# Performance work log

Measured on AMD Instinct MI355X. Metric: run time of the kernel, lower is better.

## Reference

```python
import math
import jax
import jax.numpy as jnp
from jax import lax
import numpy as np

D_MODEL = 1024
BATCH = 32
SEQ = 2048
DEPTH = 2

CHUNK = 64
Q_BLOCK = 128
ROPE_THETA = 10000.0
NORM_EPS = 1e-6

DA_HEADS = 4
DA_QK_DIM = 64
DA_V_DIM = 2 * DA_QK_DIM
DA_WIDTH = DA_HEADS * DA_V_DIM

HG_HEADS = 4
HG_DIM = 128
HG_WIDTH = HG_HEADS * HG_DIM

RW_HEADS = 8
RW_DIM = 64
RW_WIDTH = RW_HEADS * RW_DIM
RW_DECAY_LORA = 64
RW_A_LORA = 64
RW_V_LORA = 32
RW_GATE_LORA = 128
RW_GN_EPS = 64e-5
RW_COLS = (RW_WIDTH, RW_WIDTH, RW_WIDTH, RW_DECAY_LORA, RW_A_LORA, RW_GATE_LORA)
RW_SHIFT_WIDTH = sum(RW_COLS)
RW_SPLIT_IDX = tuple(np.cumsum(RW_COLS)[:-1].tolist())

N_BRANCHES = 3
FFN_HIDDEN = -(-8 * D_MODEL // (3 * 256)) * 256
ADA_WIDTH = 6 * D_MODEL

COL_SIZES = (
    2 * DA_HEADS * DA_QK_DIM, 2 * DA_HEADS * DA_QK_DIM, DA_WIDTH,
    HG_WIDTH, HG_WIDTH, HG_WIDTH, HG_WIDTH,
    RW_SHIFT_WIDTH,
    N_BRANCHES * D_MODEL,
)
IN_COLS = sum(COL_SIZES)
SPLIT_IDX = tuple(np.cumsum(COL_SIZES)[:-1].tolist())


def rms_norm(x, w, eps=NORM_EPS):
    xf = x.astype(jnp.float32)
    y = xf * lax.rsqrt(jnp.mean(xf * xf, axis=-1, keepdims=True) + eps)
    return (y * w.astype(jnp.float32)).astype(x.dtype)


def rope_tables(positions):
    inv_freq = ROPE_THETA ** (-jnp.arange(0, DA_QK_DIM, 2, dtype=jnp.float32) / DA_QK_DIM)
    ang = positions.astype(jnp.float32)[..., None] * inv_freq
    return jnp.cos(ang), jnp.sin(ang)


def apply_rope(x, cos, sin):
    cos = cos[:, :, None, None, :]
    sin = sin[:, :, None, None, :]
    x1, x2 = jnp.split(x, 2, axis=-1)
    return jnp.concatenate([x1 * cos - x2 * sin, x2 * cos + x1 * sin], axis=-1)


def diff_attention(q, k, v, cos, sin, lam_vecs, subln_w, layer_idx):
    Bn, Sn = q.shape[0], q.shape[1]
    q = apply_rope(q.reshape(Bn, Sn, DA_HEADS, 2, DA_QK_DIM).astype(jnp.float32), cos, sin) * (DA_QK_DIM ** -0.5)
    k = apply_rope(k.reshape(Bn, Sn, DA_HEADS, 2, DA_QK_DIM).astype(jnp.float32), cos, sin)
    v = v.reshape(Bn, Sn, DA_HEADS, DA_V_DIM).astype(jnp.float32)
    lam_init = 0.8 - 0.6 * math.exp(-0.3 * layer_idx)
    lv = lam_vecs.astype(jnp.float32)
    lam = jnp.exp(jnp.sum(lv[0] * lv[1])) - jnp.exp(jnp.sum(lv[2] * lv[3])) + lam_init
    outs = []
    for blk in range(Sn // Q_BLOCK):
        start = blk * Q_BLOCK
        end = start + Q_BLOCK
        s = jnp.einsum('bqhme,bkhme->bhmqk', q[:, start:end], k[:, :end])
        q_chunk = (start + jnp.arange(Q_BLOCK)) // CHUNK
        k_chunk = jnp.arange(end) // CHUNK
        allowed = k_chunk[None, :] <= q_chunk[:, None]
        p = jax.nn.softmax(jnp.where(allowed, s, -jnp.inf), axis=-1)
        pd = p[:, :, 0] - lam * p[:, :, 1]
        outs.append(jnp.einsum('bhqk,bkhd->bqhd', pd, v[:, :end]))
    o = jnp.concatenate(outs, axis=1)
    o = rms_norm(o, subln_w) * (1.0 - lam_init)
    return o.reshape(Bn, Sn, DA_WIDTH)


def hgrn2(f_pre, i_in, q_in, g_in, lb, norm_w):
    Bn, Sn = f_pre.shape[0], f_pre.shape[1]
    nc = Sn // CHUNK
    z = f_pre.astype(jnp.float32)
    lb = lb.astype(jnp.float32)
    log_f = jnp.logaddexp(jnp.log(lb), jnp.log1p(-lb) + jax.nn.log_sigmoid(z))
    key = (1.0 - lb) * jax.nn.sigmoid(-z)

    def to_chunks(t):
        return t.astype(jnp.float32).reshape(Bn, nc, CHUNK, HG_HEADS, HG_DIM).transpose(1, 0, 3, 2, 4)

    causal = jnp.tril(jnp.ones((CHUNK, CHUNK), dtype=bool))

    def chunk_step(state, inp):
        qc, kc, vc, lfc = inp
        b = jnp.cumsum(lfc, axis=2)
        rel = jnp.where(causal[:, :, None], b[:, :, :, None, :] - b[:, :, None, :, :], -jnp.inf)
        scores = jnp.einsum('bhqd,bhkd,bhqkd->bhqk', qc, kc, jnp.exp(rel))
        o_intra = jnp.einsum('bhqk,bhkv->bhqv', scores, vc)
        o_inter = jnp.einsum('bhqd,bhdv->bhqv', qc * jnp.exp(b), state)
        b_last = b[:, :, -1:, :]
        new_state = jnp.exp(b_last)[:, :, 0, :, None] * state + jnp.einsum(
            'bhkd,bhkv->bhdv', kc * jnp.exp(b_last - b), vc)
        return new_state, o_intra + o_inter

    s0 = jnp.zeros((Bn, HG_HEADS, HG_DIM, HG_DIM), jnp.float32)
    _, o = lax.scan(chunk_step, s0, (to_chunks(q_in), to_chunks(key), to_chunks(i_in), to_chunks(log_f)))
    o = o.transpose(1, 0, 3, 2, 4).reshape(Bn, Sn, HG_HEADS, HG_DIM)
    g = jax.nn.silu(g_in.astype(jnp.float32)).reshape(Bn, Sn, HG_HEADS, HG_DIM)
    return (rms_norm(o, norm_w) * g).reshape(Bn, Sn, HG_WIDTH)


def rwkv7(u, mu, w0, w2, a0, a2, g2, k_k, k_a, r_k, gn_w, gn_b, v_first, v_res):
    Bn, Sn = u.shape[0], u.shape[1]
    u = u.astype(jnp.float32)
    u_prev = jnp.pad(u, ((0, 0), (1, 0), (0, 0)))[:, :-1]
    u = u + (u_prev - u) * mu
    r, k, v, w_lo, a_lo, g_lo = jnp.split(u, RW_SPLIT_IDX, axis=-1)
    w = -jax.nn.softplus(-(w0 + jnp.tanh(w_lo) @ w2)) - 0.5
    decay = jnp.exp(-jnp.exp(w))
    a = jax.nn.sigmoid(a0 + a_lo @ a2)
    g = jax.nn.sigmoid(g_lo) @ g2
    if v_res is None:
        v_first = v
    else:
        v0, v1, v2 = v_res
        v = v + (v_first - v) * jax.nn.sigmoid(v0 + (v @ v1) @ v2)

    def heads(t):
        return t.reshape(Bn, Sn, RW_HEADS, RW_DIM)

    kk = heads(k * k_k)
    kk = kk * lax.rsqrt(jnp.maximum(jnp.sum(kk * kk, axis=-1, keepdims=True), 1e-24))
    k = k * (1.0 + (a - 1.0) * k_a)
    r_h, k_h, v_h, w_h, a_h = heads(r), heads(k), heads(v), heads(decay), heads(a)

    def step(state, inp):
        r_t, w_t, k_t, v_t, kk_t, a_t = inp
        sa = jnp.einsum('bhvk,bhk->bhv', state, -kk_t)
        state = (state * w_t[:, :, None, :] + sa[..., None] * (kk_t * a_t)[:, :, None, :]
                 + v_t[..., None] * k_t[:, :, None, :])
        return state, jnp.einsum('bhvk,bhk->bhv', state, r_t)

    s0 = jnp.zeros((Bn, RW_HEADS, RW_DIM, RW_DIM), jnp.float32)
    xs = tuple(t.transpose(1, 0, 2, 3) for t in (r_h, w_h, k_h, v_h, kk, a_h))
    _, o = lax.scan(step, s0, xs)
    o = o.transpose(1, 0, 2, 3)
    mean = jnp.mean(o, axis=-1, keepdims=True)
    var = jnp.mean(jnp.square(o - mean), axis=-1, keepdims=True)
    o = (o - mean) * lax.rsqrt(var + RW_GN_EPS) * gn_w.reshape(RW_HEADS, RW_DIM) + gn_b.reshape(RW_HEADS, RW_DIM)
    o = o + jnp.sum(r_h * k_h * r_k, axis=-1, keepdims=True) * v_h
    return o.reshape(Bn, Sn, RW_WIDTH) * g, v_first


def setup_inputs(seed: int = 0) -> dict:
    key = jax.random.key(seed)
    keys = jax.random.split(key, 40)
    counter = [0]

    def nk():
        counter[0] += 1
        return keys[counter[0] - 1]

    def normal(shape, scale):
        return jax.random.normal(nk(), shape, jnp.float32) * scale

    L, D = DEPTH, D_MODEL
    x = normal((BATCH, SEQ, D), 1.0)
    c = normal((BATCH, D), 1.0)
    offset = jax.random.randint(nk(), (BATCH, 1), 0, 1024, dtype=jnp.int32)
    positions = offset + jnp.arange(SEQ, dtype=jnp.int32)[None, :]
    return {
        "x": x,
        "c": c,
        "positions": positions,
        "ada_w": normal((L, D, ADA_WIDTH), 0.5 * D ** -0.5),
        "ada_b": normal((L, ADA_WIDTH), 0.01),
        "norm_mix_w": 1.0 + normal((L, D), 0.05),
        "norm_ffn_w": 1.0 + normal((L, D), 0.05),
        "w_in": normal((L, D, IN_COLS), D ** -0.5),
        "da_lambda": normal((L, 4, DA_QK_DIM), 0.1),
        "da_subln_w": 1.0 + normal((L, DA_V_DIM), 0.05),
        "hg_lb": normal((L, HG_WIDTH), 0.5),
        "hg_norm_w": 1.0 + normal((L, HG_DIM), 0.05),
        "rw_mu": jax.random.uniform(nk(), (L, RW_SHIFT_WIDTH), jnp.float32, 0.0, 1.0),
        "rw_w0": jax.random.uniform(nk(), (L, RW_WIDTH), jnp.float32, -6.0, -1.0),
        "rw_w2": normal((L, RW_DECAY_LORA, RW_WIDTH), RW_DECAY_LORA ** -0.5),
        "rw_a0": normal((L, RW_WIDTH), 0.1),
        "rw_a2": normal((L, RW_A_LORA, RW_WIDTH), RW_A_LORA ** -0.5),
        "rw_g2": normal((L, RW_GATE_LORA, RW_WIDTH), RW_GATE_LORA ** -0.5),
        "rw_k_k": 0.85 + normal((L, RW_WIDTH), 0.05),
        "rw_k_a": 1.0 + normal((L, RW_WIDTH), 0.05),
        "rw_r_k": normal((L, RW_HEADS, RW_DIM), 0.1),
        "rw_gn_w": 1.0 + normal((L, RW_WIDTH), 0.05),
        "rw_gn_b": normal((L, RW_WIDTH), 0.01),
        "rw_v0": normal((L - 1, RW_WIDTH), 0.1),
        "rw_v1": normal((L - 1, RW_WIDTH, RW_V_LORA), RW_WIDTH ** -0.5),
        "rw_v2": normal((L - 1, RW_V_LORA, RW_WIDTH), RW_V_LORA ** -0.5),
        "w_branch_a": normal((L, DA_WIDTH, D), DA_WIDTH ** -0.5),
        "w_branch_b": normal((L, HG_WIDTH, D), HG_WIDTH ** -0.5),
        "w_branch_c": normal((L, RW_WIDTH, D), RW_WIDTH ** -0.5),
        "w_out": normal((L, D, D), D ** -0.5),
        "ffn_w_in": normal((L, D, 2 * FFN_HIDDEN), D ** -0.5),
        "ffn_w_out": normal((L, FFN_HIDDEN, D), FFN_HIDDEN ** -0.5),
        "final_norm_w": 1.0 + normal((D,), 0.05),
    }


def reference(x, c, positions, ada_w, ada_b, norm_mix_w, norm_ffn_w, w_in, da_lambda, da_subln_w,
              hg_lb, hg_norm_w, rw_mu, rw_w0, rw_w2, rw_a0, rw_a2, rw_g2, rw_k_k, rw_k_a, rw_r_k,
              rw_gn_w, rw_gn_b, rw_v0, rw_v1, rw_v2, w_branch_a, w_branch_b, w_branch_c, w_out,
              ffn_w_in, ffn_w_out, final_norm_w):
    dt = x.dtype
    cos, sin = rope_tables(positions)
    lb_all = jnp.cumsum(jax.nn.softmax(hg_lb.astype(jnp.float32), axis=0), axis=0)
    lb_all = lb_all - lb_all[0]
    c_act = jax.nn.silu(c.astype(jnp.float32))
    v_first = None
    for l in range(DEPTH):
        ada = c_act @ ada_w[l].astype(jnp.float32) + ada_b[l].astype(jnp.float32)
        shift1, scale1, gate1, shift2, scale2, gate2 = [t[:, None, :] for t in jnp.split(ada, 6, axis=-1)]

        h = rms_norm(x, norm_mix_w[l]).astype(jnp.float32) * (1.0 + scale1) + shift1
        u = h.astype(dt) @ w_in[l]
        da_q, da_k, da_v, hg_f, hg_i, hg_q, hg_g, rw_u, gates = jnp.split(u, SPLIT_IDX, axis=-1)
        o_a = diff_attention(da_q, da_k, da_v, cos, sin, da_lambda[l], da_subln_w[l], l)
        o_b = hgrn2(hg_f, hg_i, hg_q, hg_g, lb_all[l], hg_norm_w[l])
        v_res = None if l == 0 else (rw_v0[l - 1], rw_v1[l - 1], rw_v2[l - 1])
        o_c, v_first = rwkv7(rw_u, rw_mu[l], rw_w0[l], rw_w2[l], rw_a0[l], rw_a2[l], rw_g2[l],
                             rw_k_k[l], rw_k_a[l], rw_r_k[l], rw_gn_w[l], rw_gn_b[l], v_first, v_res)
        g_a, g_b, g_c = jnp.split(jax.nn.sigmoid(gates.astype(jnp.float32)), N_BRANCHES, axis=-1)
        merged = g_a * (o_a @ w_branch_a[l]) + g_b * (o_b @ w_branch_b[l]) + g_c * (o_c @ w_branch_c[l])
        mix = merged.astype(dt) @ w_out[l]
        x = x + (gate1 * mix).astype(dt)

# ... rest of the reference not shown
```

## Files before the change

### kernel.hip

```cpp
#include <hip/hip_runtime.h>
#include <hip/hip_cooperative_groups.h>
#include <stdint.h>
#include <cstdio>
namespace cg = cooperative_groups;

typedef unsigned short bf16_t;
typedef short bf16x8 __attribute__((ext_vector_type(8)));
typedef float f32x4 __attribute__((ext_vector_type(4)));
typedef float f32x2 __attribute__((ext_vector_type(2)));
#define DEV __device__ __forceinline__
#define PHASE __device__ __forceinline__

#ifndef SINGLE_LAUNCH
#define SINGLE_LAUNCH 1
#endif

constexpr int T_TOK = 65536, DM = 1024, SEQ = 2048, US = 4864, ADAW = 6144, FFH = 2816;
constexpr size_t WIN = 0, WBA = 8650752, WBB = 9175040, WBC = 9699328, WOUT = 10223616, WFI = 11272192,
                 WFO = 17039360, WLAYER = 19922944;
constexpr int SMEM_BYTES = 80896;
constexpr int NPHASE = 20;

struct Params {
  const float* x; const float* c; const int* pos;
  const float *ada_w, *ada_b, *norm_mix_w, *norm_ffn_w, *w_in, *da_lambda, *da_subln_w, *hg_lb, *hg_norm_w;
  const float *rw_mu, *rw_w0, *rw_w2, *rw_a0, *rw_a2, *rw_g2, *rw_k_k, *rw_k_a, *rw_r_k, *rw_gn_w, *rw_gn_b;
  const float *rw_v0, *rw_v1, *rw_v2, *w_br_a, *w_br_b, *w_br_c, *w_out, *ffn_w_in, *ffn_w_out, *final_norm_w;
  float* out;
  bf16_t* wt; float* ada; bf16_t* h; bf16_t* u; bf16_t* vT; bf16_t* vfirst; float* vlo; unsigned* counters;
};

DEV unsigned short f2bf(float f) { unsigned u = __float_as_uint(f); u += 0x7FFFu + ((u >> 16) & 1u); return (unsigned short)(u >> 16); }
DEV float bf2f(unsigned short h) { return __uint_as_float(((unsigned)h) << 16); }
DEV unsigned pack2(float a, float b) { return (unsigned)f2bf(a) | ((unsigned)f2bf(b) << 16); }
DEV float sigm(float x) { return 1.f / (1.f + __expf(-x)); }
DEV float lo16(unsigned v) { return __uint_as_float(v << 16); }
DEV float hi16(unsigned v) { return __uint_as_float(v & 0xFFFF0000u); }
#define UNPACK8(v, f) { f[0]=lo16(v.x); f[1]=hi16(v.x); f[2]=lo16(v.y); f[3]=hi16(v.y); f[4]=lo16(v.z); f[5]=hi16(v.z); f[6]=lo16(v.w); f[7]=hi16(v.w); }
#define PACK8(f) make_uint4(pack2(f[0],f[1]), pack2(f[2],f[3]), pack2(f[4],f[5]), pack2(f[6],f[7]))
template <int CTRL> DEV float dpp(float x) { return __int_as_float(__builtin_amdgcn_update_dpp(0, __float_as_int(x), CTRL, 0xF, 0xF, true)); }
DEV float red8_sum(float x) { x += dpp<0xB1>(x); x += dpp<0x4E>(x); x += dpp<0x141>(x); return x; }
DEV float red16_sum(float x) { x = red8_sum(x); x += dpp<0x140>(x); return x; }
DEV float red16_max(float x) { x = fmaxf(x, dpp<0xB1>(x)); x = fmaxf(x, dpp<0x4E>(x)); x = fmaxf(x, dpp<0x141>(x)); x = fmaxf(x, dpp<0x140>(x)); return x; }
DEV float wave_sum(float x) {
  x = red16_sum(x);
  const int xi = __float_as_int(x);
  return __int_as_float(__builtin_amdgcn_readlane(xi, 0)) + __int_as_float(__builtin_amdgcn_readlane(xi, 16)) +
         __int_as_float(__builtin_amdgcn_readlane(xi, 32)) + __int_as_float(__builtin_amdgcn_readlane(xi, 48));
}
DEV int opaque_tid() { int t = threadIdx.x & 255; asm volatile("" : "+v"(t)); return t; }
DEV int opaque_tid512() { int t = threadIdx.x; asm volatile("" : "+v"(t)); return t; }
DEV int vhalf() { return __builtin_amdgcn_readfirstlane((int)(threadIdx.x >> 8)); }
DEV int vblock() { return (int)blockIdx.x * 2 + vhalf(); }
DEV int vgrid() { return (int)gridDim.x * 2; }
DEV bf16x8 as_frag(uint4 v) { union { uint4 u; bf16x8 b; } c; c.u = v; return c.b; }
#define MFMA(a, b, c) __builtin_amdgcn_mfma_f32_16x16x32_bf16(a, b, c, 0, 0, 0)

template <int NT>
DEV void gemm_tile(const int tid_in, const bf16_t* A, int lda, const bf16_t* B, int ldb, int K, char* smem,
                   f32x4 (&acc)[4][NT]) {
  int tid = tid_in; asm volatile("" : "+v"(tid));
  constexpr int BN = NT * 32;
  constexpr int LS = 64;
  bf16_t* As = (bf16_t*)smem;
  bf16_t* Bs = As + 2 * 128 * LS;
  const int lane = tid & 63, wave = tid >> 6, wr = wave >> 1, wc = wave & 1;
  const int fr = lane & 15, fq = lane >> 4;
  constexpr int NB = BN * 8 / 256;
#pragma unroll
  for (int m = 0; m < 4; ++m)
#pragma unroll
    for (int n = 0; n < NT; ++n) acc[m][n] = (f32x4){0.f, 0.f, 0.f, 0.f};
  const int nk = K >> 6;
  const int lrow = tid >> 3, lcc = tid & 7;
  const bf16_t* Ap = A + (size_t)lrow * lda + ((lcc ^ (lrow & 7)) * 8);
  const bf16_t* Bp = B + (size_t)lrow * ldb + ((lcc ^ (lrow & 7)) * 8);
  const size_t a32 = (size_t)32 * lda, b32 = (size_t)32 * ldb;
  const int rofs0 = (fq ^ (fr & 7)) * 8, rofs1 = rofs0 ^ 32;
#define GT_DMA(buf, koff)                                                                                    \
  {                                                                                                          \
    bf16_t* Ad = As + (buf) * 128 * LS + tid * 8;                                                            \
    bf16_t* Bd = Bs + (buf) * BN * LS + tid * 8;                                                             \
    _Pragma("unroll") for (int i = 0; i < 4; ++i)                                                            \
      __builtin_amdgcn_global_load_lds((const unsigned*)(Ap + i * a32 + (koff)), (unsigned*)(Ad + i * 32 * LS), 16, 0, 0); \
    _Pragma("unroll") for (int i = 0; i < NB; ++i)                                                           \
      __builtin_amdgcn_global_load_lds((const unsigned*)(Bp + i * b32 + (koff)), (unsigned*)(Bd + i * 32 * LS), 16, 0, 0); \
  }
  GT_DMA(0, 0)
  asm volatile("s_waitcnt vmcnt(0)" ::: "memory");
  __syncthreads();
  for (int kt = 0; kt < nk; ++kt) {
    const int buf = kt & 1;
    if (kt + 1 < nk) GT_DMA(buf ^ 1, (kt + 1) * 64)
    const bf16_t* Ab = As + buf * 128 * LS + (wr * 64 + fr) * LS;
    const bf16_t* Bb = Bs + buf * BN * LS + (wc * (NT * 16) + fr) * LS;
#pragma unroll
    for (int ks = 0; ks < 2; ++ks) {
      const int ro = ks ? rofs1 : rofs0;
      bf16x8 af[4], bfr[NT];
#pragma unroll
      for (int m = 0; m < 4; ++m) af[m] = *(const bf16x8*)(Ab + m * 16 * LS + ro);
#pragma unroll
      for (int n = 0; n < NT; ++n) bfr[n] = *(const bf16x8*)(Bb + n * 16 * LS + ro);
#pragma unroll
      for (int m = 0; m < 4; ++m)
#pragma unroll
        for (int n = 0; n < NT; ++n) acc[m][n] = MFMA(af[m], bfr[n], acc[m][n]);
    }
    asm volatile("s_waitcnt vmcnt(0)" ::: "memory");
    __syncthreads();
  }
#undef GT_DMA
}

template <int NT>
DEV void stage_acc(const int tid, float* Cs, const f32x4 (&acc)[4][NT]) {
  constexpr int LDC = NT * 32 + 4;
  const int lane = tid & 63, wave = tid >> 6, wr = wave >> 1, wc = wave & 1, fr = lane & 15, fq = lane >> 4;
#pragma unroll
  for (int m = 0; m < 4; ++m)
#pragma unroll
    for (int n = 0; n < NT; ++n)
#pragma unroll
      for (int j = 0; j < 4; ++j) Cs[(wr * 64 + m * 16 + fq * 4 + j) * LDC + wc * (NT * 16) + n * 16 + fr] = acc[m][n][j];
}

DEV void gemm_tile256(const int tid, const bf16_t* A, int lda, const bf16_t* B, int ldb, int K, char* smem,
                      f32x4 (&acc)[8][4]) {
  bf16_t* As = (bf16_t*)smem;
  bf16_t* Bs = As + 3 * 8192;
  const int lane = tid & 63, wave = tid >> 6, wr = wave >> 1, wc = wave & 1;
  const int fr = lane & 15, fq = lane >> 4;
#pragma unroll
  for (int m = 0; m < 8; ++m)
#pragma unroll
    for (int n = 0; n < 4; ++n) acc[m][n] = (f32x4){0.f, 0.f, 0.f, 0.f};
  const int nk = K >> 5;
  const int drow = tid >> 2, dphys = tid & 3, dg = (0 - (tid >> 4)) & 3;
  const bf16_t* Ap = A + (size_t)drow * lda + ((dphys ^ dg) * 8);
  const bf16_t* Bp = B + (size_t)drow * ldb + ((dphys ^ dg) * 8);
  const size_t a64 = (size_t)64 * lda, b64 = (size_t)64 * ldb;
  const int rofs = (fq ^ ((0 - (fr >> 2)) & 3)) * 8;
#define G2_DMA(st, kk)                                                                                        \
  {                                                                                                           \
    bf16_t* Ad = As + (st) * 8192 + tid * 8;                                                                  \
    bf16_t* Bd = Bs + (st) * 4096 + tid * 8;                                                                  \
    _Pragma("unroll") for (int i = 0; i < 4; ++i)                                                             \
      __builtin_amdgcn_global_load_lds((const unsigned*)(Ap + i * a64 + (kk) * 32), (unsigned*)(Ad + i * 2048), 16, 0, 0); \
    _Pragma("unroll") for (int i = 0; i < 2; ++i)                                                             \
      __builtin_amdgcn_global_load_lds((const unsigned*)(Bp + i * b64 + (kk) * 32), (unsigned*)(Bd + i * 2048), 16, 0, 0); \
  }
  G2_DMA(0, 0)
  G2_DMA(1, 1)
  int st = 0;
  for (int kt = 0; kt < nk; ++kt) {
    if (kt + 1 < nk) asm volatile("s_waitcnt vmcnt(6)" ::: "memory");
    else asm volatile("s_waitcnt vmcnt(0)" ::: "memory");
    __builtin_amdgcn_s_barrier();
    asm volatile("" ::: "memory");
    const int s2 = (st >= 1) ? st - 1 : 2;
    const bool pf = (kt + 2 < nk);
    bf16_t* Ad = As + s2 * 8192 + tid * 8;
    bf16_t* Bd = Bs + s2 * 4096 + tid * 8;
    const bf16_t* Asrc = Ap + (kt + 2) * 32;
    const bf16_t* Bsrc = Bp + (kt + 2) * 32;
    const bf16_t* Ab = As + st * 8192 + (wr * 128 + fr) * 32 + rofs;
    const bf16_t* Bb = Bs + st * 4096 + (wc * 64 + fr) * 32 + rofs;
    bf16x8 bfr[4], af[4];
#pragma unroll
    for (int n = 0; n < 4; ++n) bfr[n] = *(const bf16x8*)(Bb + n * 512);
#pragma unroll
    for (int m = 0; m < 4; ++m) af[m] = *(const bf16x8*)(Ab + m * 512);
#pragma unroll
    for (int m = 0; m < 8; ++m) {
#pragma unroll
      for (int n = 0; n < 4; ++n) acc[m][n] = MFMA(af[m & 3], bfr[n], acc[m][n]);
      if (m + 4 < 8) af[m & 3] = *(const bf16x8*)(Ab + (m + 4) * 512);
      if (pf) {
        if (m < 4) __builtin_amdgcn_global_load_lds((const unsigned*)(Asrc + m * a64), (unsigned*)(Ad + m * 2048), 16, 0, 0);
        else if (m < 6) __builtin_amdgcn_global_load_lds((const unsigned*)(Bsrc + (m - 4) * b64), (unsigned*)(Bd + (m - 4) * 2048), 16, 0, 0);
      }
      __builtin_amdgcn_sched_barrier(0);
    }
    st = (st == 2) ? 0 : st + 1;
  }
#undef G2_DMA
  __syncthreads();
}

template <int PS>
DEV void stage_half(const int tid, float* Cs, const f32x4 (&acc)[8][4]) {
  const int lane = tid & 63, wave = tid >> 6, wr = wave >> 1, wc = wave & 1, fr = lane & 15, fq = lane >> 4;
#pragma unroll
  for (int m = 0; m < 4; ++m)
#pragma unroll
    for (int n = 0; n < 4; ++n)
#pragma unroll
      for (int j = 0; j < 4; ++j) Cs[(wr * 64 + m * 16 + fq * 4 + j) * 132 + wc * 64 + n * 16 + fr] = acc[PS * 4 + m][n][j];
}
#define RMAP(r, ps) ((((r) >> 6) << 7) + (ps) * 64 + ((r) & 63))

DEV void gemm_tile512(const int T, const bf16_t* A, int lda, const bf16_t* B, int ldb, int K, char* smem0,
                      f32x4 (&acc)[8][4]) {
  bf16_t* As = (bf16_t*)smem0;
  bf16_t* Bs = As + 3 * 8192;
  const int lane = T & 63, wave = T >> 6, wr = wave >> 2, wc = wave & 3;
  const int fr = lane & 15, fq = lane >> 4;
#pragma unroll
  for (int m = 0; m < 8; ++m)
#pragma unroll
    for (int n = 0; n < 4; ++n) acc[m][n] = (f32x4){0.f, 0.f, 0.f, 0.f};
  const int nk = K >> 5;
  const int drow = T >> 2, dphys = T & 3, dg = (0 - (T >> 4)) & 3;
  const bf16_t* Ap = A + (size_t)drow * lda + ((dphys ^ dg) * 8);
  const bf16_t* Bp = B + (size_t)drow * ldb + ((dphys ^ dg) * 8);
  const size_t a128 = (size_t)128 * lda, b128 = (size_t)128 * ldb;
  const int rofs = (fq ^ ((0 - (fr >> 2)) & 3)) * 8;
#pragma unroll
  for (int ps = 0; ps < 2; ++ps)
#pragma unroll
    for (int i = 0; i < 2; ++i) {
      __builtin_amdgcn_global_load_lds((const unsigned*)(Ap + i * a128 + ps * 32), (unsigned*)(As + ps * 8192 + T * 8 + i * 4096), 16, 0, 0);
      __builtin_amdgcn_global_load_lds((const unsigned*)(Bp + i * b128 + ps * 32), (unsigned*)(Bs + ps * 8192 + T * 8 + i * 4096), 16, 0, 0);
    }
  int st = 0;
  for (int kt = 0; kt < nk; ++kt) {
    if (kt + 1 < nk) asm volatile("s_waitcnt vmcnt(4)" ::: "memory");
    else asm volatile("s_waitcnt vmcnt(0)" ::: "memory");
    __builtin_amdgcn_s_barrier();
    asm volatile("" ::: "memory");
    const int s2 = (st >= 1) ? st - 1 : 2;
    const bool pf = (kt + 2 < nk);
    bf16_t* Ad = As + s2 * 8192 + T * 8;
    bf16_t* Bd = Bs + s2 * 8192 + T * 8;
    const bf16_t* Asrc = Ap + (kt + 2) * 32;
    const bf16_t* Bsrc = Bp + (kt + 2) * 32;
    const bf16_t* Ab = As + st * 8192 + (wr * 128 + fr) * 32 + rofs;
    const bf16_t* Bb = Bs + st * 8192 + (wc * 64 + fr) * 32 + rofs;
    bf16x8 bfr[4], af[4];
#pragma unroll
    for (int n = 0; n < 4; ++n) bfr[n] = *(const bf16x8*)(Bb + n * 512);
#pragma unroll
    for (int m = 0; m < 4; ++m) af[m] = *(const bf16x8*)(Ab + m * 512);
#pragma unroll
    for (int m = 0; m < 8; ++m) {
#pragma unroll
      for (int n = 0; n < 4; ++n) acc[m][n] = MFMA(af[m & 3], bfr[n], acc[m][n]);
      if (m + 4 < 8) af[m & 3] = *(const bf16x8*)(Ab + (m + 4) * 512);
      if (pf) {
        if (m == 1) __builtin_amdgcn_global_load_lds((const unsigned*)(Asrc), (unsigned*)(Ad), 16, 0, 0);
        else if (m == 2) __builtin_amdgcn_global_load_lds((const unsigned*)(Asrc + a128), (unsigned*)(Ad + 4096), 16, 0, 0);
        else if (m == 3) __builtin_amdgcn_global_load_lds((const unsigned*)(Bsrc), (unsigned*)(Bd), 16, 0, 0);
        else if (m == 4) __builtin_amdgcn_global_load_lds((const unsigned*)(Bsrc + b128), (unsigned*)(Bd + 4096), 16, 0, 0);
      }
      __builtin_amdgcn_sched_barrier(0);
    }
    st = (st == 2) ? 0 : st + 1;
  }
  __syncthreads();
}
template <int PS>
DEV void stage_half512(const int T, float* Cs, const f32x4 (&acc)[8][4]) {
  const int lane = T & 63, wave = T >> 6, wc = wave & 3, fr = lane & 15, fq = lane >> 4;
#pragma unroll
  for (int m = 0; m < 4; ++m)
#pragma unroll
    for (int n = 0; n < 4; ++n)
#pragma unroll
      for (int j = 0; j < 4; ++j) Cs[((wc >> 1) * 64 + m * 16 + fq * 4 + j) * 132 + (wc & 1) * 64 + n * 16 + fr] = acc[PS * 4 + m][n][j];
}
#define GROW(r, ps) (row0 + (size_t)(hf * 128 + (ps) * 64 + ((r) & 63)))
#define TNC(r) (tn * 2 + ((r) >> 6))

DEV bool tile_for(int it, int nM, int nN, int& tm, int& tn) {
  const int nx = (gridDim.x >> 3) * 2;
  const int xcd = blockIdx.x & 7, local = (blockIdx.x >> 3) * 2 + vhalf();
  const long id = ((long)it * 8 + xcd) * nx + local;
  if (local >= nx || id >= (long)nM * nN) return false;
  const int per_group = 8 * nN;
  const int g = (int)(id / per_group), r = (int)(id % per_group);
  tn = r >> 3; tm = g * 8 + (r & 7);
  return true;
}

DEV bool tile_for_real(int it, int nM, int nN, int& tm, int& tn) {
  const int nx = (gridDim.x >> 3);
  const int xcd = blockIdx.x & 7, local = (blockIdx.x >> 3);
  const long id = ((long)it * 8 + xcd) * nx + local;
  if (local >= nx || id >= (long)nM * nN) return false;
  const int per_group = 8 * nN;
  const int g = (int)(id / per_group), r = (int)(id % per_group);
  tn = r >> 3; tm = g * 8 + (r & 7);
  return true;
}

PHASE void phase_prep(const Params& p, char* smem) {
  const int tid = opaque_tid();
  const int vb = vblock(), vg = vgrid();
  if (vb == 0 && tid < 8) p.counters[tid] = 0u;
  if (vb == 0) for (int i = tid; i < 3456; i += 256) p.counters[256 + i] = 0u;
  float* tile = (float*)smem;
  const int NCONV = 2 * 4864, NADA = 192;
  for (int item0 = vb; item0 < NCONV + NADA; item0 += vg) {
    const int item = (item0 < NADA) ? (NCONV + item0) : (item0 - NADA);
    if (item < NCONV) {
      const int l = item / 4864; int r = item % 4864;
      const float* src; int K, Nsrc, nT, perm = 0; size_t dst;
      if (r < 2112) { src = p.w_in + (size_t)l * 1024 * 8448; K = 1024; Nsrc = 8448; dst = WIN; nT = 132; }
      else if (r < 2240) { r -= 2112; src = p.w_br_a + (size_t)l * 512 * 1024; K = 512; Nsrc = 1024; dst = WBA; nT = 16; }
      else if (r < 2368) { r -= 2240; src = p.w_br_b + (size_t)l * 512 * 1024; K = 512; Nsrc = 1024; dst = WBB; nT = 16; }
      else if (r < 2496) { r -= 2368; src = p.w_br_c + (size_t)l * 512 * 1024; K = 512; Nsrc = 1024; dst = WBC; nT = 16; }
      else if (r < 2752) { r -= 2496; src = p.w_out + (size_t)l * 1024 * 1024; K = 1024; Nsrc = 1024; dst = WOUT; nT = 16; }
      else if (r < 4160) { r -= 2752; src = p.ffn_w_in + (size_t)l * 1024 * 5632; K = 1024; Nsrc = 5632; dst = WFI; nT = 88; perm = 1; }
      else { r -= 4160; src = p.ffn_w_out + (size_t)l * 2816 * 1024; K = 2816; Nsrc = 1024; dst = WFO; nT = 16; }
      const int kt = r / nT, nt = r % nT;
      const int colbase = perm ? ((nt & 1) * FFH + 64 * (nt >> 1)) : nt * 64;
      __syncthreads();
#pragma unroll
      for (int i = 0; i < 16; ++i) {
        const int k = i * 4 + (tid >> 6), j = tid & 63;
        tile[k * 65 + j] = src[(size_t)(kt * 64 + k) * Nsrc + colbase + j];
      }
      __syncthreads();
      const int row = tid >> 2, kc = (tid & 3) * 16;
      float f[16];
#pragma unroll
      for (int i = 0; i < 16; ++i) f[i] = tile[(kc + i) * 65 + row];
      bf16_t* d = p.wt + (size_t)l * WLAYER + dst + (size_t)(nt * 64 + row) * K + kt * 64 + kc;
      *(uint4*)d = make_uint4(pack2(f[0], f[1]), pack2(f[2], f[3]), pack2(f[4], f[5]), pack2(f[6], f[7]));
      *(uint4*)(d + 8) = make_uint4(pack2(f[8], f[9]), pack2(f[10], f[11]), pack2(f[12], f[13]), pack2(f[14], f[15]));
    } else {
      const int a = item - NCONV;
      const int l = a / 96, r = a % 96, ntile = r >> 2, bg = r & 3;
      float* cact = (float*)smem;
      __syncthreads();
      for (int i = tid; i < 8 * 1024; i += 256) {
        const float cv = p.c[(size_t)(bg * 8 + (i >> 10)) * DM + (i & 1023)];
        cact[i] = cv * sigm(cv);
      }
      __syncthreads();
      const int n = ntile * 256 + tid;
      const float* W = p.ada_w + (size_t)l * DM * ADAW + n;
      float acc[8];
#pragma unroll
      for (int b = 0; b < 8; ++b) acc[b] = 0.f;
      for (int k0 = 0; k0 < DM; k0 += 16) {
        float w[16];
#pragma unroll
        for (int kk = 0; kk < 16; ++kk) w[kk] = W[(size_t)(k0 + kk) * ADAW];
#pragma unroll
        for (int kk = 0; kk < 16; ++kk)
#pragma unroll
          for (int b = 0; b < 8; ++b) acc[b] += cact[b * 1024 + k0 + kk] * w[kk];
      }
      const float bias = p.ada_b[l * ADAW + n];
#pragma unroll
      for (int b = 0; b < 8; ++b) p.ada[((size_t)l * 32 + bg * 8 + b) * ADAW + n] = acc[b] + bias;
    }
  }
}

PHASE void phase_norm(const float* __restrict__ x, const float* __restrict__ w, const float* __restrict__ ada_l,
                    int shift_off, int scale_off, bf16_t* __restrict__ h) {
  const int tid = opaque_tid();
  const int lane = tid & 63, wave = tid >> 6;
  for (int row = vblock() * 4 + wave; row < T_TOK; row += vgrid() * 4) {
    const float* xr = x + (size_t)row * DM;
    float4 v[4]; float ss = 0.f;
#pragma unroll
    for (int i = 0; i < 4; ++i) { v[i] = *(const float4*)(xr + i * 256 + lane * 4); ss += v[i].x * v[i].x + v[i].y * v[i].y + v[i].z * v[i].z + v[i].w * v[i].w; }
    ss = wave_sum(ss);
    const float rstd = rsqrtf(ss * (1.f / DM) + 1e-6f);
    const float* ad = ada_l + (size_t)(row / SEQ) * ADAW;
#pragma unroll
    for (int i = 0; i < 4; ++i) {
      const int col = i * 256 + lane * 4;
      const float4 ww = *(const float4*)(w + col), sc = *(const float4*)(ad + scale_off + col), sh = *(const float4*)(ad + shift_off + col);
      const float o0 = v[i].x * rstd * ww.x * (1.f + sc.x) + sh.x, o1 = v[i].y * rstd * ww.y * (1.f + sc.y) + sh.y;
      const float o2 = v[i].z * rstd * ww.z * (1.f + sc.z) + sh.z, o3 = v[i].w * rstd * ww.w * (1.f + sc.w) + sh.w;
      *(uint2*)(h + (size_t)row * DM + col) = make_uint2(pack2(o0, o1), pack2(o2, o3));
    }
  }
}

PHASE void phase_final(float* __restrict__ x, const float* __restrict__ w) {
  const int tid = opaque_tid();
  const int lane = tid & 63, wave = tid >> 6;
  for (int row = vblock() * 4 + wave; row < T_TOK; row += vgrid() * 4) {
    float* xr = x + (size_t)row * DM;
    float4 v[4]; float ss = 0.f;
#pragma unroll
    for (int i = 0; i < 4; ++i) { v[i] = *(const float4*)(xr + i * 256 + lane * 4); ss += v[i].x * v[i].x + v[i].y * v[i].y + v[i].z * v[i].z + v[i].w * v[i].w; }
    ss = wave_sum(ss);
    const float rstd = rsqrtf(ss * (1.f / DM) + 1e-6f);
#pragma unroll
    for (int i = 0; i < 4; ++i) {
      const int col = i * 256 + lane * 4;
      const float4 ww = *(const float4*)(w + col);
      *(float4*)(xr + col) = make_float4(v[i].x * rstd * ww.x, v[i].y * rstd * ww.y, v[i].z * rstd * ww.z, v[i].w * rstd * ww.w);
    }
  }
}

PHASE void phase_gemm_in(const Params& p, int l, char* smem0) {
  const bf16_t* Wt = p.wt + (size_t)l * WLAYER + WIN;
  const int T = opaque_tid512(), tid = T & 255, hf = vhalf();
  float* Cs = (float*)(smem0 + hf * SMEM_BYTES);
  for (int it = 0;; ++it) {
    int tm, tn;
    if (!tile_for_real(it, 256, 21, tm, tn)) break;
    f32x4 acc[8][4];
    gemm_tile512(T, p.h + (size_t)tm * 256 * DM, DM, Wt + (size_t)tn * 256 * DM, DM, DM, smem0, acc);
    const size_t row0 = (size_t)tm * 256;
#pragma unroll
    for (int ps = 0; ps < 2; ++ps) {
      if (ps == 0) stage_half512<0>(T, Cs, acc); else stage_half512<1>(T, Cs, acc);
      __syncthreads();
      if (tn < 4) {
        const float qs = (tn < 2) ? 0.125f : 1.f;
        const int ch = tid & 15, g = ch >> 3, cc = ch & 7;
        if (cc < 4) {
#pragma unroll 1
          for (int i = 0; i < 8; ++i) {
            const int r = (tid >> 4) + i * 16;
            const size_t grow = GROW(r, ps);
            const float pos = (float)p.pos[grow];
            const float* c1 = Cs + r * 132 + g * 64 + cc * 8;
            float o1[8], o2[8];
#pragma unroll
            for (int e = 0; e < 8; ++e) {
              const float x1 = c1[e], x2 = c1[32 + e];
              const float inv = exp2f(-(float)(cc * 8 + e) * 0.41524101186092029f);
              float rev = pos * inv * 0.15915494309189535f;
              rev -= rintf(rev);
              const float sn = __builtin_amdgcn_sinf(rev), cs = __builtin_amdgcn_cosf(rev);
              o1[e] = (x1 * cs - x2 * sn) * qs; o2[e] = (x2 * cs + x1 * sn) * qs;
            }
            bf16_t* d = p.u + grow * US + TNC(r) * 128 + g * 64 + cc * 8;
            *(uint4*)d = PACK8(o1);
            *(uint4*)(d + 32) = PACK8(o2);
          }
        }
      } else if (tn < 6) {
        const int b = (int)(row0 / SEQ), s0 = (int)(row0 % SEQ);
        const int rch = tid & 15;
        const int vc0 = (TNC(rch * 8) - 8) * 128;
#pragma unroll 1
        for (int i = 0; i < 8; ++i) {
          const int c = (tid >> 4) + i * 16;
          float f[8];
#pragma unroll
          for (int j = 0; j < 8; ++j) f[j] = Cs[(rch * 8 + j) * 132 + c];
          *(uint4*)(p.vT + ((size_t)b * 512 + vc0 + c) * SEQ + s0 + hf * 128 + ps * 64 + ((rch * 8) & 63)) = PACK8(f);
        }
      } else {
        const int ch = tid & 15;
#pragma unroll 1
        for (int i = 0; i < 8; ++i) {
          const int r = (tid >> 4) + i * 16;
          const float4 a = *(const float4*)(Cs + r * 132 + ch * 8), b = *(const float4*)(Cs + r * 132 + ch * 8 + 4);
          *(uint4*)(p.u + GROW(r, ps) * US + TNC(r) * 128 - 512 + ch * 8) = make_uint4(pack2(a.x, a.y), pack2(a.z, a.w), pack2(b.x, b.y), pack2(b.z, b.w));
        }
      }
      __syncthreads();
    }
  }
}

PHASE void phase_vlo(const Params& p, int l, char* smem) {
  float* vs = (float*)smem;
  const int tid = opaque_tid();
  const float* mu = p.rw_mu + (size_t)l * 1792 + 1024;
  const float* v1 = p.rw_v1;
  for (int item = vblock(); item < T_TOK / 32; item += vgrid()) {
    const size_t tok0 = (size_t)item * 32;
    __syncthreads();
#pragma unroll 1
    for (int i = 0; i < 8; ++i) {
      const int c = tid + i * 256;
      const int t = c >> 6, cc = c & 63;
      const size_t tok = tok0 + t;
      const uint4 cur = *(const uint4*)(p.u + tok * US + 3072 + 1024 + cc * 8);
      uint4 prv = make_uint4(0, 0, 0, 0);
      if ((tok % SEQ) != 0) prv = *(const uint4*)(p.u + (tok - 1) * US + 3072 + 1024 + cc * 8);
      float a[8], b[8];
      UNPACK8(cur, a); UNPACK8(prv, b);
#pragma unroll
      for (int e = 0; e < 8; ++e) vs[t * 512 + cc * 8 + e] = a[e] + (b[e] - a[e]) * mu[cc * 8 + e];
    }
    __syncthreads();
    const int j = tid & 31, tg = tid >> 5;
    float acc[4] = {0.f, 0.f, 0.f, 0.f};
    for (int k0 = 0; k0 < 512; k0 += 16) {
      float w[16];
#pragma unroll
      for (int kk = 0; kk < 16; ++kk) w[kk] = v1[(k0 + kk) * 32 + j];
#pragma unroll
      for (int kk = 0; kk < 16; ++kk)
#pragma unroll
        for (int i = 0; i < 4; ++i) acc[i] += vs[(tg * 4 + i) * 512 + k0 + kk] * w[kk];
    }
#pragma unroll
    for (int i = 0; i < 4; ++i) p.vlo[(tok0 + tg * 4 + i) * 32 + j] = acc[i];
  }
}

PHASE void att_item(const Params& p, int l, int item, char* smem) {
  const int qc = 31 - (item >> 7);
  const int bh = item & 127, b = bh >> 2, h = bh & 3;
  const int tid = opaque_tid(), lane = tid & 63, wave = tid >> 6, fr = lane & 15, fq = lane >> 4;
  const int m = wave >> 1, rh = wave & 1;
  bf16_t* Ks = (bf16_t*)smem;
  bf16_t* Vt = Ks + 2 * 64 * 64;
  bf16_t* Ps = Vt + 128 * 64;
  float* Ox = (float*)smem;
  const size_t tok0 = (size_t)b * SEQ + (size_t)qc * 64;
  const float* lv = p.da_lambda + (size_t)l * 256;
  float d1 = 0.f, d2 = 0.f;
  for (int i = 0; i < 64; ++i) { d1 += lv[i] * lv[64 + i]; d2 += lv[128 + i] * lv[192 + i]; }
  const float lam_init = 0.8f - 0.6f * __expf(-0.3f * (float)l);
  const float lam = __expf(d1) - __expf(d2) + lam_init;

  bf16x8 qf[2][2];
#pragma unroll
  for (int mt = 0; mt < 2; ++mt)
#pragma unroll
    for (int ks = 0; ks < 2; ++ks)
      qf[mt][ks] = *(const bf16x8*)(p.u + (tok0 + rh * 32 + mt * 16 + fr) * US + h * 128 + m * 64 + ks * 32 + fq * 8);
  f32x4 o[2][8];
  float mx[2][4], ls[2][4];
#pragma unroll
  for (int mt = 0; mt < 2; ++mt) {
#pragma unroll
    for (int n = 0; n < 8; ++n) o[mt][n] = (f32x4){0.f, 0.f, 0.f, 0.f};
#pragma unroll
    for (int j = 0; j < 4; ++j) { mx[mt][j] = -1e30f; ls[mt][j] = 0.f; }
  }
  bf16_t* Pw = Ps + wave * 32 * 72;
  const int drow = tid >> 3, dlog = ((tid & 7) ^ ((tid >> 3) & 7)) * 8;
  const bf16_t* Kg = p.u + ((size_t)b * SEQ + (drow & 63)) * US + 512 + h * 128 + dlog;
  const bf16_t* Vg = p.vT + ((size_t)b * 512 + h * 128 + drow) * SEQ + dlog;
  const int rsw = fr & 7;
#define ATT_DMA_K(kt_)                                                                                              \
  _Pragma("unroll") for (int i = 0; i < 4; ++i)                                                                     \
    __builtin_amdgcn_global_load_lds((const unsigned*)(Kg + ((size_t)(kt_) * 64 + (i & 1) * 32) * US + (i >> 1) * 64), \
                                     (unsigned*)(Ks + tid * 8 + i * 2048), 16, 0, 0);
#define ATT_DMA_V(kt_)                                                                                              \
  _Pragma("unroll") for (int i = 0; i < 4; ++i)                                                                     \
    __builtin_amdgcn_global_load_lds((const unsigned*)(Vg + (size_t)(i * 32) * SEQ + (kt_) * 64),                  \
                                     (unsigned*)(Vt + tid * 8 + i * 2048), 16, 0, 0);
  __syncthreads();
  ATT_DMA_K(0)
  for (int kt = 0; kt <= qc; ++kt) {
    asm volatile("s_waitcnt vmcnt(0)" ::: "memory");
    __syncthreads();
    ATT_DMA_V(kt)
    f32x4 s[2][4];
#pragma unroll
    for (int mt = 0; mt < 2; ++mt)
#pragma unroll
// ... 847 lines not shown
```

Before: 11.06 ms.

## Switch 512-tile GEMM to BK=64 double buffering with one barrier per step

The 512-wide GEMM tile loop moves from a 3-stage ring of K=32 slices to a 2-stage double buffer of K=64 slices. The LDS swizzle changes to an 8-way XOR pattern to match. Each iteration now runs two K sub-steps between barriers, halving barrier and waitcnt overhead per unit of K. In exchange, prefetch depth drops to one stage and the loop waits for vmcnt(0) every iteration, which may expose more global-load latency.

```diff
diff --git a/kernel.hip b/kernel.hip
--- a/kernel.hip
+++ b/kernel.hip
@@ -203,59 +203,59 @@
 DEV void gemm_tile512(const int T, const bf16_t* A, int lda, const bf16_t* B, int ldb, int K, char* smem0,
                       f32x4 (&acc)[8][4]) {
   bf16_t* As = (bf16_t*)smem0;
-  bf16_t* Bs = As + 3 * 8192;
+  bf16_t* Bs = As + 2 * 16384;
   const int lane = T & 63, wave = T >> 6, wr = wave >> 2, wc = wave & 3;
   const int fr = lane & 15, fq = lane >> 4;
 #pragma unroll
   for (int m = 0; m < 8; ++m)
 #pragma unroll
     for (int n = 0; n < 4; ++n) acc[m][n] = (f32x4){0.f, 0.f, 0.f, 0.f};
-  const int nk = K >> 5;
-  const int drow = T >> 2, dphys = T & 3, dg = (0 - (T >> 4)) & 3;
-  const bf16_t* Ap = A + (size_t)drow * lda + ((dphys ^ dg) * 8);
-  const bf16_t* Bp = B + (size_t)drow * ldb + ((dphys ^ dg) * 8);
-  const size_t a128 = (size_t)128 * lda, b128 = (size_t)128 * ldb;
-  const int rofs = (fq ^ ((0 - (fr >> 2)) & 3)) * 8;
-#pragma unroll
-  for (int ps = 0; ps < 2; ++ps)
-#pragma unroll
-    for (int i = 0; i < 2; ++i) {
-      __builtin_amdgcn_global_load_lds((const unsigned*)(Ap + i * a128 + ps * 32), (unsigned*)(As + ps * 8192 + T * 8 + i * 4096), 16, 0, 0);
-      __builtin_amdgcn_global_load_lds((const unsigned*)(Bp + i * b128 + ps * 32), (unsigned*)(Bs + ps * 8192 + T * 8 + i * 4096), 16, 0, 0);
-    }
-  int st = 0;
+  const int nk = K >> 6;
+  const int drow = T >> 3, dlog = ((T & 7) ^ ((T >> 3) & 7)) * 8;
+  const bf16_t* Ap = A + (size_t)drow * lda + dlog;
+  const bf16_t* Bp = B + (size_t)drow * ldb + dlog;
+  const size_t a64 = (size_t)64 * lda, b64 = (size_t)64 * ldb;
+  const int rofs0 = (fq ^ (fr & 7)) * 8, rofs1 = rofs0 ^ 32;
+#pragma unroll
+  for (int i = 0; i < 4; ++i) {
+    __builtin_amdgcn_global_load_lds((const unsigned*)(Ap + i * a64), (unsigned*)(As + T * 8 + i * 4096), 16, 0, 0);
+    __builtin_amdgcn_global_load_lds((const unsigned*)(Bp + i * b64), (unsigned*)(Bs + T * 8 + i * 4096), 16, 0, 0);
+  }
+  asm volatile("s_waitcnt vmcnt(0)" ::: "memory");
+  __syncthreads();
   for (int kt = 0; kt < nk; ++kt) {
-    if (kt + 1 < nk) asm volatile("s_waitcnt vmcnt(4)" ::: "memory");
-    else asm volatile("s_waitcnt vmcnt(0)" ::: "memory");
+    const int buf = kt & 1;
+    const bool pf = (kt + 1 < nk);
+    bf16_t* Ad = As + (buf ^ 1) * 16384 + T * 8;
+    bf16_t* Bd = Bs + (buf ^ 1) * 16384 + T * 8;
+    const bf16_t* Asrc = Ap + (kt + 1) * 64;
+    const bf16_t* Bsrc = Bp + (kt + 1) * 64;
+    const bf16_t* Ab = As + buf * 16384 + (wr * 128 + fr) * 64;
+    const bf16_t* Bb = Bs + buf * 16384 + (wc * 64 + fr) * 64;
+#pragma unroll
+    for (int ks = 0; ks < 2; ++ks) {
+      const int ro = ks ? rofs1 : rofs0;
+      bf16x8 bfr[4], af[4];
+#pragma unroll
+      for (int n = 0; n < 4; ++n) bfr[n] = *(const bf16x8*)(Bb + n * 1024 + ro);
+#pragma unroll
+      for (int m = 0; m < 4; ++m) af[m] = *(const bf16x8*)(Ab + m * 1024 + ro);
+#pragma unroll
+      for (int m = 0; m < 8; ++m) {
+#pragma unroll
+        for (int n = 0; n < 4; ++n) acc[m][n] = MFMA(af[m & 3], bfr[n], acc[m][n]);
+        if (m + 4 < 8) af[m & 3] = *(const bf16x8*)(Ab + (m + 4) * 1024 + ro);
+        if (pf && (m & 1)) {
+          const int piece = ks * 4 + (m >> 1);
+          if (piece < 4) __builtin_amdgcn_global_load_lds((const unsigned*)(Asrc + piece * a64), (unsigned*)(Ad + piece * 4096), 16, 0, 0);
+          else __builtin_amdgcn_global_load_lds((const unsigned*)(Bsrc + (piece - 4) * b64), (unsigned*)(Bd + (piece - 4) * 4096), 16, 0, 0);
+        }
+        __builtin_amdgcn_sched_barrier(0);
+      }
+    }
+    asm volatile("s_waitcnt vmcnt(0)" ::: "memory");
     __builtin_amdgcn_s_barrier();
     asm volatile("" ::: "memory");
-    const int s2 = (st >= 1) ? st - 1 : 2;
-    const bool pf = (kt + 2 < nk);
-    bf16_t* Ad = As + s2 * 8192 + T * 8;
-    bf16_t* Bd = Bs + s2 * 8192 + T * 8;
-    const bf16_t* Asrc = Ap + (kt + 2) * 32;
-    const bf16_t* Bsrc = Bp + (kt + 2) * 32;
-    const bf16_t* Ab = As + st * 8192 + (wr * 128 + fr) * 32 + rofs;
-    const bf16_t* Bb = Bs + st * 8192 + (wc * 64 + fr) * 32 + rofs;
-    bf16x8 bfr[4], af[4];
-#pragma unroll
-    for (int n = 0; n < 4; ++n) bfr[n] = *(const bf16x8*)(Bb + n * 512);
-#pragma unroll
-    for (int m = 0; m < 4; ++m) af[m] = *(const bf16x8*)(Ab + m * 512);
-#pragma unroll
-    for (int m = 0; m < 8; ++m) {
-#pragma unroll
-      for (int n = 0; n < 4; ++n) acc[m][n] = MFMA(af[m & 3], bfr[n], acc[m][n]);
-      if (m + 4 < 8) af[m & 3] = *(const bf16x8*)(Ab + (m + 4) * 512);
-      if (pf) {
-        if (m == 1) __builtin_amdgcn_global_load_lds((const unsigned*)(Asrc), (unsigned*)(Ad), 16, 0, 0);
-        else if (m == 2) __builtin_amdgcn_global_load_lds((const unsigned*)(Asrc + a128), (unsigned*)(Ad + 4096), 16, 0, 0);
-        else if (m == 3) __builtin_amdgcn_global_load_lds((const unsigned*)(Bsrc), (unsigned*)(Bd), 16, 0, 0);
-        else if (m == 4) __builtin_amdgcn_global_load_lds((const unsigned*)(Bsrc + b128), (unsigned*)(Bd + 4096), 16, 0, 0);
-      }
-      __builtin_amdgcn_sched_barrier(0);
-    }
-    st = (st == 2) ? 0 : st + 1;
   }
   __syncthreads();
 }
```

Result: no change. 11.00 ms (-0.6%).
